# Optimization experiments

Measured on AMD Instinct MI355X. Metric: run time of the kernel, lower is better.

## Reference

```python
import math
import jax
import jax.numpy as jnp
from jax import lax

D_MODEL = 2048
BATCH = 2
SEQ = 8192
DEPTH = 2
DEC_BATCH = 16
DEC_SEQ = 64
PAST_LEN = 4096

CHUNK = 64
Q_BLOCK = 128
N_MIXERS = 2
N_LAYERS_A = (DEPTH + N_MIXERS - 1) // N_MIXERS
N_LAYERS_B = DEPTH // N_MIXERS
HEAD_DIM = 128
N_HEADS_A = D_MODEL // HEAD_DIM
N_KV_A = 4
GROUP_A = N_HEADS_A // N_KV_A
N_IDX_HEADS = 16
IDX_DIM = 128
TOPK_MAX = 256
REL_BUCKETS = 32
REL_MAX_DIST = 128
N_HEADS_B = D_MODEL // HEAD_DIM
D_FF = 4 * D_MODEL
PLE_DIM = 256
LN_EPS = 1e-5
DEEPNORM_ALPHA = (2 * DEPTH) ** 0.25
DEEPNORM_BETA = (8 * DEPTH) ** -0.25
NEG_INF = -1e30
WIDTHS_A = (N_HEADS_A * HEAD_DIM, N_KV_A * HEAD_DIM, N_KV_A * HEAD_DIM,
            N_IDX_HEADS * IDX_DIM, IDX_DIM, N_IDX_HEADS)
SPLIT_A = [sum(WIDTHS_A[:i + 1]) for i in range(len(WIDTHS_A) - 1)]
D_IN_A = sum(WIDTHS_A)
D_IN_B = 3 * N_HEADS_B * HEAD_DIM


def layer_norm(x, g, b):
    xf = x.astype(jnp.float32)
    mu = jnp.mean(xf, axis=-1, keepdims=True)
    var = jnp.mean(jnp.square(xf - mu), axis=-1, keepdims=True)
    y = (xf - mu) * lax.rsqrt(var + LN_EPS)
    return (y * g.astype(jnp.float32) + b.astype(jnp.float32)).astype(x.dtype)


def t5_bucket(rel):
    nb = REL_BUCKETS // 2
    n = -rel
    ret = jnp.where(n < 0, nb, 0)
    n = jnp.abs(n)
    max_exact = nb // 2
    nf = jnp.maximum(n, 1).astype(jnp.float32)
    large = max_exact + (jnp.log(nf / max_exact) / math.log(REL_MAX_DIST / max_exact)
                         * (nb - max_exact)).astype(jnp.int32)
    large = jnp.minimum(large, nb - 1)
    return ret + jnp.where(n < max_exact, n, large)


def dsa_project(x, w_in):
    B, T, _ = x.shape
    q, k, v, qi, ki, wi = jnp.split(x @ w_in, SPLIT_A, axis=-1)
    q = q.reshape(B, T, N_KV_A, GROUP_A, HEAD_DIM)
    k = k.reshape(B, T, N_KV_A, HEAD_DIM)
    v = v.reshape(B, T, N_KV_A, HEAD_DIM)
    qi = qi.reshape(B, T, N_IDX_HEADS, IDX_DIM)
    return q, k, v, qi, ki, wi


def dsa_attend(q, qi, wi, q_pos, k_all, v_all, ki_all, topk, rel_bias):
    B, Tq = q.shape[0], q.shape[1]
    S = k_all.shape[1]
    rel = jax.nn.relu(jnp.einsum('bthd,bsd->bths', qi, ki_all).astype(jnp.float32) * IDX_DIM ** -0.5)
    w = wi.astype(jnp.float32) * N_IDX_HEADS ** -0.5
    score = jnp.einsum('bth,bths->bts', w, rel)
    k_pos = jnp.arange(S, dtype=jnp.int32)
    admissible = (k_pos[None, :] // CHUNK) <= (q_pos[:, None] // CHUNK)
    score = jnp.where(admissible[None], score, NEG_INF)
    _, idx = lax.top_k(score, topk)
    valid = (idx // CHUNK) <= (q_pos[None, :, None] // CHUNK)
    bidx = jnp.arange(B)[:, None, None]
    k_sel = k_all[bidx, idx]
    v_sel = v_all[bidx, idx]
    logits = jnp.einsum('btkgd,btskd->btkgs', q, k_sel).astype(jnp.float32) * HEAD_DIM ** -0.5
    bias = rel_bias[t5_bucket(idx - q_pos[None, :, None])].astype(jnp.float32)
    bias = bias.reshape(B, Tq, topk, N_KV_A, GROUP_A).transpose(0, 1, 3, 4, 2)
    logits = jnp.where(valid[:, :, None, None, :], logits + bias, NEG_INF)
    p = jax.nn.softmax(logits, axis=-1).astype(v_all.dtype)
    o = jnp.einsum('btkgs,btskd->btkgd', p, v_sel)
    return o.reshape(B, Tq, N_HEADS_A * HEAD_DIM)


def to_blocks(a):
    B, T = a.shape[0], a.shape[1]
    return a.reshape((B, T // Q_BLOCK, Q_BLOCK) + a.shape[2:]).swapaxes(0, 1)


def from_blocks(o):
    nblk, B = o.shape[0], o.shape[1]
    return o.swapaxes(0, 1).reshape((B, nblk * Q_BLOCK) + o.shape[3:])


def mixer_a_prompt(x, w_in, w_out, rel_bias):
    B, T, _ = x.shape
    q, k, v, qi, ki, wi = dsa_project(x, w_in)
    topk = min(TOPK_MAX, T // 4)
    starts = jnp.arange(T // Q_BLOCK, dtype=jnp.int32) * Q_BLOCK

    def one_block(args):
        qb, qib, wib, start = args
        q_pos = start + jnp.arange(Q_BLOCK, dtype=jnp.int32)
        return dsa_attend(qb, qib, wib, q_pos, k, v, ki, topk, rel_bias)

    o = from_blocks(lax.map(one_block, (to_blocks(q), to_blocks(qi), to_blocks(wi), starts)))
    return o @ w_out, k, v, ki


def mixer_a_sample(x, cache_k, cache_v, cache_ki, w_in, w_out, rel_bias):
    B, n, _ = x.shape
    P = cache_k.shape[1]
    q, k, v, qi, ki, wi = dsa_project(x, w_in)
    k_all = jnp.concatenate([cache_k, k], axis=1)
    v_all = jnp.concatenate([cache_v, v], axis=1)
    ki_all = jnp.concatenate([cache_ki, ki], axis=1)
    topk = min(TOPK_MAX, (P + n) // 4)
    q_pos = P + jnp.arange(n, dtype=jnp.int32)
    o = dsa_attend(q, qi, wi, q_pos, k_all, v_all, ki_all, topk, rel_bias)
    return o @ w_out, k, v, ki


def sb_project(x, w_in):
    B, T, _ = x.shape
    q, k, v = jnp.split(x @ w_in, 3, axis=-1)
    shp = (B, T, N_HEADS_B, HEAD_DIM)
    return q.reshape(shp), k.reshape(shp), v.reshape(shp)


def sb_attend(q, k_all, v_all, q_pos):
    B, Tq = q.shape[0], q.shape[1]
    S = k_all.shape[1]
    z = jnp.einsum('bthd,bshd->bhts', q, k_all).astype(jnp.float32) * HEAD_DIM ** -0.5
    k_pos = jnp.arange(S, dtype=jnp.int32)
    m = k_pos[None, :] < q_pos[:, None]
    log_1m = jnp.where(m, jax.nn.log_sigmoid(-z), 0.0)
    later = lax.cumsum(log_1m, axis=3, reverse=True) - log_1m
    a = jnp.where(m, jnp.exp(jax.nn.log_sigmoid(z) + later), 0.0).astype(v_all.dtype)
    o = jnp.einsum('bhts,bshd->bthd', a, v_all)
    return o.reshape(B, Tq, N_HEADS_B * HEAD_DIM)


def mixer_b_prompt(x, w_in, w_out):
    B, T, _ = x.shape
    q, k, v = sb_project(x, w_in)
    starts = jnp.arange(T // Q_BLOCK, dtype=jnp.int32) * Q_BLOCK

    def one_block(args):
        qb, start = args
        q_pos = start + jnp.arange(Q_BLOCK, dtype=jnp.int32)
        return sb_attend(qb, k, v, q_pos)

    o = from_blocks(lax.map(one_block, (to_blocks(q), starts)))
    return o @ w_out, k, v


def mixer_b_sample(x, cache_k, cache_v, w_in, w_out):
    B, n, _ = x.shape
    P = cache_k.shape[1]
    q, k, v = sb_project(x, w_in)
    k_all = jnp.concatenate([cache_k, k], axis=1)
    v_all = jnp.concatenate([cache_v, v], axis=1)
    q_pos = P + jnp.arange(n, dtype=jnp.int32)
    o = sb_attend(q, k_all, v_all, q_pos)
    return o @ w_out, k, v


def finish_layer(x, mix, p_i, ln1g, ln1b, ln2g, ln2b, wu, wd, wp, wg):
    x = layer_norm(DEEPNORM_ALPHA * x + mix, ln1g, ln1b)
    h = jnp.square(jax.nn.relu(x @ wu)) @ wd
    x = layer_norm(DEEPNORM_ALPHA * x + h, ln2g, ln2b)
    return x + jax.nn.sigmoid(x @ wg) * (p_i @ wp)


def setup_inputs(seed: int = 0) -> dict:
    key = jax.random.key(seed)
    ks = jax.random.split(key, 22)

    def nrm(k, shape, scale=1.0):
        return jax.random.normal(k, shape, jnp.float32) * scale

    hd_a = N_HEADS_A * HEAD_DIM
    hd_b = N_HEADS_B * HEAD_DIM
    return {
        'x_prompt': nrm(ks[0], (BATCH, SEQ, D_MODEL)),
        'x_sample': nrm(ks[1], (DEC_BATCH, DEC_SEQ, D_MODEL)),
        'cache_k_a': nrm(ks[2], (N_LAYERS_A, DEC_BATCH, PAST_LEN, N_KV_A, HEAD_DIM)),
        'cache_v_a': nrm(ks[3], (N_LAYERS_A, DEC_BATCH, PAST_LEN, N_KV_A, HEAD_DIM)),
        'cache_kidx_a': nrm(ks[4], (N_LAYERS_A, DEC_BATCH, PAST_LEN, IDX_DIM)),
        'cache_k_b': nrm(ks[5], (N_LAYERS_B, DEC_BATCH, PAST_LEN, N_HEADS_B, HEAD_DIM)),
        'cache_v_b': nrm(ks[6], (N_LAYERS_B, DEC_BATCH, PAST_LEN, N_HEADS_B, HEAD_DIM)),
        'p_prompt': nrm(ks[7], (DEPTH, BATCH, SEQ, PLE_DIM)),
        'p_sample': nrm(ks[8], (DEPTH, DEC_BATCH, DEC_SEQ, PLE_DIM)),
        'rel_bias': nrm(ks[9], (REL_BUCKETS, N_HEADS_A), 0.5),
        'w_in_a': nrm(ks[10], (N_LAYERS_A, D_MODEL, D_IN_A), D_MODEL ** -0.5),
        'w_out_a': nrm(ks[11], (N_LAYERS_A, hd_a, D_MODEL), DEEPNORM_BETA * hd_a ** -0.5),
        'w_in_b': nrm(ks[12], (N_LAYERS_B, D_MODEL, D_IN_B), D_MODEL ** -0.5),
        'w_out_b': nrm(ks[13], (N_LAYERS_B, hd_b, D_MODEL), DEEPNORM_BETA * hd_b ** -0.5),
        'ln1_g': 1.0 + nrm(ks[14], (DEPTH, D_MODEL), 0.01),
        'ln1_b': nrm(ks[15], (DEPTH, D_MODEL), 0.01),
        'ln2_g': 1.0 + nrm(ks[16], (DEPTH, D_MODEL), 0.01),
        'ln2_b': nrm(ks[17], (DEPTH, D_MODEL), 0.01),
        'w_up': nrm(ks[18], (DEPTH, D_MODEL, D_FF), D_MODEL ** -0.5),
        'w_down': nrm(ks[19], (DEPTH, D_FF, D_MODEL), DEEPNORM_BETA * D_FF ** -0.5),
        'w_ple': nrm(ks[20], (DEPTH, PLE_DIM, D_MODEL), PLE_DIM ** -0.5),
        'w_ple_gate': nrm(ks[21], (DEPTH, D_MODEL, D_MODEL), D_MODEL ** -0.5),
    }


def reference(x_prompt, x_sample, cache_k_a, cache_v_a, cache_kidx_a, cache_k_b, cache_v_b,
              p_prompt, p_sample, rel_bias, w_in_a, w_out_a, w_in_b, w_out_b,
              ln1_g, ln1_b, ln2_g, ln2_b, w_up, w_down, w_ple, w_ple_gate):
    xp, xs = x_prompt, x_sample
    ka_p, va_p, kia_p, kb_p, vb_p = [], [], [], [], []
    ka_s, va_s, kia_s, kb_s, vb_s = [], [], [], [], []
    for i in range(DEPTH):
        j = i // N_MIXERS
        if i % N_MIXERS == 0:
            mix_p, k_new, v_new, ki_new = mixer_a_prompt(xp, w_in_a[j], w_out_a[j], rel_bias)
            ka_p.append(k_new)
            va_p.append(v_new)
            kia_p.append(ki_new)
            mix_s, k_new, v_new, ki_new = mixer_a_sample(xs, cache_k_a[j], cache_v_a[j], cache_kidx_a[j],
                                                         w_in_a[j], w_out_a[j], rel_bias)
            ka_s.append(k_new)
            va_s.append(v_new)
            kia_s.append(ki_new)
        else:
            mix_p, k_new, v_new = mixer_b_prompt(xp, w_in_b[j], w_out_b[j])
            kb_p.append(k_new)
            vb_p.append(v_new)
            mix_s, k_new, v_new = mixer_b_sample(xs, cache_k_b[j], cache_v_b[j], w_in_b[j], w_out_b[j])
            kb_s.append(k_new)
            vb_s.append(v_new)
        xp = finish_layer(xp, mix_p, p_prompt[i], ln1_g[i], ln1_b[i], ln2_g[i], ln2_b[i],
                          w_up[i], w_down[i], w_ple[i], w_ple_gate[i])
        xs = finish_layer(xs, mix_s, p_sample[i], ln1_g[i], ln1_b[i], ln2_g[i], ln2_b[i],
                          w_up[i], w_down[i], w_ple[i], w_ple_gate[i])
    return (xp, xs,
            jnp.stack(ka_p), jnp.stack(va_p), jnp.stack(kia_p), jnp.stack(kb_p), jnp.stack(vb_p),
            jnp.stack(ka_s), jnp.stack(va_s), jnp.stack(kia_s), jnp.stack(kb_s), jnp.stack(vb_s))
```

## Files before the change

kernel.hip:

```cpp
#include <hip/hip_runtime.h>
#include <cstdio>
#include <cstdint>
#ifndef MK_PER_PHASE
#define MK_PER_PHASE 0
#endif
#ifndef MK_PH_MASK
#define MK_PH_MASK 0xffffffffu
#endif
constexpr int NWAVES = 8, NTHREADS = 512;
constexpr int DM = 2048, SEQ = 8192, MP = 16384, DECB = 16, DECS = 64, MS = 1024, MT = 17408, PAST = 4096, SALL = 4160;
constexpr int NINA = 5264, NINA_PAD = 5376, NINB = 6144, DFF = 8192, PLE = 256, HD = 128, KVW = 512, TOPK = 256;
constexpr float LN_EPS = 1e-5f, ALPHA = 1.41421356237309515f;
constexpr float QK_SCALE = 0.08838834764831845f;
constexpr float WI_SCALE = 0.25f * 0.08838834764831845f;
constexpr int NPH = 19;

constexpr size_t O_Y = 0;
constexpr size_t O_KAP = (size_t)MT * DM, O_VAP = O_KAP + (size_t)MP * KVW, O_KIP = O_VAP + (size_t)MP * KVW;
constexpr size_t O_KBP = O_KIP + (size_t)MP * HD, O_VBP = O_KBP + (size_t)MP * DM;
constexpr size_t O_KAS = O_VBP + (size_t)MP * DM, O_VAS = O_KAS + (size_t)MS * KVW, O_KIS = O_VAS + (size_t)MS * KVW;
constexpr size_t O_KBS = O_KIS + (size_t)MS * HD, O_VBS = O_KBS + (size_t)MS * DM, O_END = O_VBS + (size_t)MS * DM;
static_assert(O_END == 127008768, "d_out layout");

constexpr size_t MiB = 1u << 20;
constexpr size_t WS_CTL = 0, CTL_ZERO_BYTES = 1 * MiB;
constexpr size_t WS_WINA = 2 * MiB, WS_WOUTA = 23 * MiB, WS_WINB = 31 * MiB, WS_WOUTB = 55 * MiB, WS_WUP = 63 * MiB, WS_WDOWN = 127 * MiB, WS_WG = 191 * MiB, WS_WP = 207 * MiB;
constexpr size_t WS_PB = 210 * MiB, WS_XB = 228 * MiB, WS_X1B = 296 * MiB, WS_X2B = 364 * MiB, WS_QB = 432 * MiB, WS_OB = 500 * MiB, WS_QIB = 568 * MiB;
constexpr size_t WS_KAP = 636 * MiB, WS_VAP = 652 * MiB, WS_KAS = 668 * MiB, WS_VAS = 733 * MiB, WS_KIP = 798 * MiB, WS_KIS = 802 * MiB, WS_WI = 819 * MiB;
constexpr size_t WS_IDX = 821 * MiB, WS_CNT = 838 * MiB, WS_RES = 840 * MiB, WS_Y0 = 976 * MiB, WS_PW = 1112 * MiB, WS_H = 1248 * MiB;
constexpr size_t WS_SCP = 1248 * MiB  , WS_SCS = 1760 * MiB, WS_PART = 1778 * MiB  , WS_END = 1842 * MiB;
static_assert(WS_WINA + (size_t)NINA_PAD * DM * 2 <= WS_WOUTA && WS_PB + (size_t)2 * MT * PLE * 2 <= WS_XB && WS_XB + (size_t)MT * DM * 2 <= WS_X1B && WS_KAS + (size_t)DECB * SALL * KVW * 2 <= WS_VAS
              && WS_KIS + (size_t)DECB * SALL * HD * 2 <= WS_WI && WS_WI + (size_t)MT * 16 * 4 <= WS_IDX && WS_IDX + (size_t)MT * TOPK * 4 <= WS_CNT && WS_RES + (size_t)MT * DM * 4 <= WS_Y0
              && WS_H + (size_t)MT * DFF * 2 <= WS_SCS && WS_SCP + (size_t)MP * SEQ * 4 <= WS_SCS && WS_SCS + (size_t)MS * SALL * 4 <= WS_PART && WS_PART + (size_t)8 * MS * DM * 4 <= WS_END, "d_ws map");
constexpr size_t D_VAP = (WS_VAP - WS_KAP) / 2, D_KAS = (WS_KAS - WS_KAP) / 2, D_VAS = (WS_VAS - WS_KAP) / 2, D_KIS = (WS_KIS - WS_KIP) / 2;
constexpr int CW_BAR = 4096;
constexpr int CW_QSC = 8192;

constexpr int RING_BYTES = 135168;
constexpr int LDSCTL_OFF = RING_BYTES, MISC_OFF = LDSCTL_OFF + 320;
constexpr int LDS_BYTES = 147456;
static_assert(MISC_OFF + 128 <= LDS_BYTES, "LDS map");

#define GAS __attribute__((address_space(1)))
#define LAS __attribute__((address_space(3)))
typedef unsigned short bf16;
typedef unsigned v4u __attribute__((ext_vector_type(4)));
typedef unsigned v2u __attribute__((ext_vector_type(2)));
typedef float f32x4 __attribute__((ext_vector_type(4)));
typedef float f32x2 __attribute__((ext_vector_type(2)));
typedef float f32x16 __attribute__((ext_vector_type(16)));
typedef short bf16x8 __attribute__((ext_vector_type(8)));
typedef __bf16 bf16x2_t __attribute__((ext_vector_type(2)));
#define LDS_WAIT() asm volatile("s_waitcnt lgkmcnt(0)" ::: "memory")
#define VM_WAIT() asm volatile("s_waitcnt vmcnt(0)" ::: "memory")
__device__ __forceinline__ unsigned pk2(float lo, float hi) { f32x2 v = {lo, hi}; bf16x2_t b = __builtin_convertvector(v, bf16x2_t); return __builtin_bit_cast(unsigned, b); }
__device__ __forceinline__ float bf_lo(unsigned w) { return __uint_as_float(w << 16); }
__device__ __forceinline__ float bf_hi(unsigned w) { return __uint_as_float(w & 0xffff0000u); }
__device__ __forceinline__ float dot2bf(unsigned a, unsigned b, float c) { return __builtin_amdgcn_fdot2_f32_bf16(__builtin_bit_cast(bf16x2_t, a), __builtin_bit_cast(bf16x2_t, b), c, false); }
// ... 37 lines not shown
        _Pragma("unroll") for (int bj = 0; bj < 2; ++bj) { const int cl = bj * HALF + wc * 32 + 8 * fq; const f32x4 v0 = acc[ai][bj][m][0], v1 = acc[ai][bj][m][1]; __VA_ARGS__ } asm volatile("" ::: "memory"); }

struct EpiInA {
    static constexpr bool PERM = true, AFTER_DRAIN = false;
    bf16_t *Q, *QI, *KAP, *KIP; float* WI; float* out;
    __device__ __forceinline__ void operator()(const f32x4 (&acc)[2][2][4][2], const Unit& u, int wr, int wc, int fr, int fq) const {
        const int pn = u.pn; const bool samp = u.pm >= 64;
        float* fb = nullptr; bf16_t* bb; int ld; bool remap = false;
        if (pn < 8) { bb = Q + pn * BM; ld = ::DM; }
        else if (pn < 12) { const bool isv = pn >= 10; const int c0 = (pn & 1) * BM; ld = ::KVW; remap = samp;
            fb = out + (samp ? (isv ? ::O_VAS : ::O_KAS) - (size_t)::MP * ::KVW : (isv ? ::O_VAP : ::O_KAP)) + c0;
            bb = KAP + (samp ? (isv ? ::D_VAS : ::D_KAS) : (isv ? ::D_VAP : (size_t)0)) + c0; }
        else if (pn < 20) { bb = QI + (pn - 12) * BM; ld = ::DM; }
        else { ld = ::HD; remap = samp; fb = out + (samp ? ::O_KIS - (size_t)::MP * ::HD : ::O_KIP); bb = KIP + (samp ? ::D_KIS : (size_t)0); }
        PG8_EPI_LOOP(
            const int rs = row - ::MP; const size_t brow = remap ? ((size_t)(rs >> 6) * ::SALL + ::PAST + (rs & 63)) : (size_t)row;
            if (pn == 20 && cl >= 128) { if (cl < 144) st_f32x8(WI + (size_t)row * 16 + (cl - 128), v0 * ::WI_SCALE, v1 * ::WI_SCALE); }
            else { if (fb) st_f32x8(fb + (size_t)row * ld + cl, v0, v1); st_bf16x8(bb + brow * ld + cl, v0, v1); }
        )
    }
};
struct EpiInB {
    static constexpr bool PERM = true, AFTER_DRAIN = false;
    bf16_t* Q; float* out;
    __device__ __forceinline__ void operator()(const f32x4 (&acc)[2][2][4][2], const Unit& u, int wr, int wc, int fr, int fq) const {
        const int pn = u.pn; const bool samp = u.pm >= 64;
        PG8_EPI_LOOP(
            if (pn < 8) st_bf16x8(Q + (size_t)row * ::DM + pn * BM + cl, v0, v1);
            else { const bool isv = pn >= 16; const int c = (pn - (isv ? 16 : 8)) * BM + cl;
                float* of = out + (samp ? (isv ? ::O_VBS : ::O_KBS) + (size_t)(row - ::MP) * ::DM : (isv ? ::O_VBP : ::O_KBP) + (size_t)row * ::DM) + c; st_f32x8(of, v0, v1); }
        )
    }
};
struct EpiResid {
    static constexpr bool PERM = true, AFTER_DRAIN = false;
    const float* x; float* RES;
    __device__ __forceinline__ void operator()(const f32x4 (&acc)[2][2][4][2], const Unit& u, int wr, int wc, int fr, int fq) const {
        const int pn = u.pn;
        PG8_EPI_LOOP_F(
            const size_t off = (size_t)row * ::DM + pn * BM + cl; const f32x4 x0 = *(const f32x4*)(x + off), x1 = *(const f32x4*)(x + off + 4);
            st_f32x8(RES + off, x0 * ::ALPHA + v0, x1 * ::ALPHA + v1);
        )
    }
};
struct EpiPart {
    static constexpr bool PERM = true, AFTER_DRAIN = false;
    float* PART;
    __device__ __forceinline__ void operator()(const f32x4 (&acc)[2][2][4][2], const Unit& u, int wr, int wc, int fr, int fq) const {
        const int pn = u.pn; float* base = PART + (size_t)u.ks * ::MS * ::DM;
        PG8_EPI_LOOP( st_f32x8(base + (size_t)(row - ::MP) * ::DM + pn * BM + cl, v0, v1); )
    }
};
struct SplitOrder {
// ... 344 lines not shown
            for (int g = 0; g < 4; ++g) *(f32x4*)(sp + 8 * g) = (f32x4){acc[4 * g], acc[4 * g + 1], acc[4 * g + 2], acc[4 * g + 3]};
        }
        __syncthreads();
    }
}

__device__ __forceinline__ unsigned tokey(float f) { const unsigned u = __float_as_uint(f); return (u & 0x80000000u) ? ~u : (u | 0x80000000u); }
__device__ __forceinline__ void select_phase(const Ctx& C, const float* SCP, const float* SCS, int* IDX, int* CNT) {
    LAS unsigned* hist = (LAS unsigned*)(C.lds + C.wave * 1024);
    const int lane = C.lane; const unsigned long long ltm = (1ull << lane) - 1ull;
    for (int row = C.gw; row < MT; row += C.NGW) {
        int n; const float* sc;
        if (row < MP) { const int t = row & (SEQ - 1); n = 64 * ((t >> 6) + 1); sc = SCP + (size_t)row * SEQ; } else { n = SALL; sc = SCS + (size_t)(row - MP) * SALL; }
        int* ip = IDX + (size_t)row * TOPK;
        if (n <= TOPK) {
#pragma unroll
            for (int k = 0; k < 4; ++k) { const int i = lane + 64 * k; ip[i] = (i < n) ? i : 0; }
            if (lane == 0) CNT[row] = n;
            continue;
        }
        v4u kreg[32];
#pragma unroll
        for (int it = 0; it < 32; ++it) { kreg[it] = (v4u){0u, 0u, 0u, 0u};
            if (it * 256 < n) { if (it * 256 + lane * 4 < n) { const f32x4 v = *(const f32x4*)(sc + it * 256 + lane * 4); kreg[it] = (v4u){tokey(v.x), tokey(v.y), tokey(v.z), tokey(v.w)}; } } }
        unsigned prefix = 0u, mask = 0u, krem = TOPK;
        for (int pass = 0; pass < 4; ++pass) {
            const int shift = 24 - 8 * pass;
            *(LAS v4u*)(hist + 4 * lane) = (v4u){0u, 0u, 0u, 0u};
            LDS_WAIT();
#pragma unroll
            for (int it = 0; it < 32; ++it) if (it * 256 < n) {
#pragma unroll
                for (int e = 0; e < 4; ++e) { const unsigned key = kreg[it][e]; if ((key & mask) == prefix && it * 256 + lane * 4 < n) __hip_atomic_fetch_add(hist + ((key >> shift) & 255u), 1u, __ATOMIC_RELAXED, __HIP_MEMORY_SCOPE_WORKGROUP); } }
            LDS_WAIT();
            const v4u hc = *(const LAS v4u*)(hist + 4 * lane);
            const unsigned tot = hc.x + hc.y + hc.z + hc.w; unsigned x = tot;
#pragma unroll
            for (int o = 1; o < 64; o <<= 1) { const unsigned y = __shfl_down(x, o); if (lane + o < 64) x += y; }
            const unsigned a3 = x - tot, a2 = a3 + hc.w, a1 = a2 + hc.z, a0 = a1 + hc.y;
            int fe = -1; unsigned fa = 0u;
            if (a3 < krem && krem <= a3 + hc.w) { fe = 3; fa = a3; } else if (a2 < krem && krem <= a2 + hc.z) { fe = 2; fa = a2; }
            else if (a1 < krem && krem <= a1 + hc.y) { fe = 1; fa = a1; } else if (a0 < krem && krem <= a0 + hc.x) { fe = 0; fa = a0; }
            const unsigned long long bal = __ballot(fe >= 0); const int src = bal ? (__ffsll((long long)bal) - 1) : 0;
            const unsigned d = (unsigned)__shfl(4 * lane + fe, src), above = (unsigned)__shfl((int)fa, src);
            krem -= above; prefix |= d << shift; mask |= 0xffu << shift;
        }
        int outc = 0, eqs = 0;
#pragma unroll
        for (int it = 0; it < 32; ++it) if (it * 256 < n) {
            const bool inr = it * 256 + lane * 4 < n;
            bool eq[4], sel[4];
#pragma unroll
            for (int e = 0; e < 4; ++e) { eq[e] = inr && kreg[it][e] == prefix; sel[e] = inr && kreg[it][e] > prefix; }
            const unsigned long long anyeq = __ballot(eq[0] || eq[1] || eq[2] || eq[3]);
            if (anyeq) {
                const int mine = (int)eq[0] + (int)eq[1] + (int)eq[2] + (int)eq[3];
                int below = 0, total = 0;
#pragma unroll
                for (int e = 0; e < 4; ++e) { const unsigned long long bb = __ballot(eq[e]); below += __popcll(bb & ltm); total += __popcll(bb); }
                int r = eqs + below;
#pragma unroll
                for (int e = 0; e < 4; ++e) { if (eq[e]) { if ((unsigned)r < krem) sel[e] = true; ++r; } }
                eqs += total; (void)mine;
            }
#pragma unroll
            for (int e = 0; e < 4; ++e) { const unsigned long long sb = __ballot(sel[e]); const int pos = outc + __popcll(sb & ltm); if (sel[e] && pos < TOPK) ip[pos] = it * 256 + lane * 4 + e; outc += __popcll(sb); }
        }
        if (lane == 0) CNT[row] = outc < TOPK ? outc : TOPK;
    }
}

__device__ __forceinline__ int t5_bucket(int n  ) {
    const int ret = (n < 0) ? 16 : 0; n = n < 0 ? -n : n;
    if (n < 8) return ret + n;
    const int lg = 31 - __builtin_clz((unsigned)(n * n));
    const int large = 2 + lg; return ret + (large < 15 ? large : 15);
// ... 71 lines not shown
    v4u st = (v4u){0u, 0u, 0u, 0u};
#pragma unroll
    for (int hq = 0; hq < 4; ++hq) { unsigned pk[4];
#pragma unroll
        for (int i = 0; i < 4; ++i) { float x = o[hq][i].x, y = o[hq][i].y; x += __shfl_xor(x, 16); x += __shfl_xor(x, 32); y += __shfl_xor(y, 16); y += __shfl_xor(y, 32); pk[i] = pk2(x, y); }
        if (ks == hq) st = (v4u){pk[0], pk[1], pk[2], pk[3]}; }
    *(v4u*)(OB + (size_t)row * DM + (4 * g + ks) * HD + 8 * dc) = st;
    LDS_WAIT();
}
__device__ __forceinline__ void sattn_phase(const Ctx& C, const float* rel_bias, const bf16* QB, const bf16* KAP, const bf16* VAP, const bf16* KAS, const bf16* VAS, const int* IDX, const int* CNT, bf16* OB) {
    LAS float* biasl = (LAS float*)C.lds;
    LAS int* idxl = (LAS int*)(C.lds + 2048 + C.wave * 5120); LAS float* lg = (LAS float*)(C.lds + 2048 + C.wave * 5120 + 1024);
    if (C.tid < 512) biasl[C.tid] = rel_bias[C.tid];
    __syncthreads();
    const int x8 = C.bx & 7, g = x8 & 3, par = x8 >> 2, wi = (C.bx >> 3) * NWAVES + C.wave, nw = (C.G >> 3) * NWAVES;
    for (int k = wi; k < SEQ + 512; k += nw) {
        if (k < SEQ) { const int row = par * SEQ + k;
            sattn_task(row, g, k, KAP + (size_t)par * SEQ * KVW + g * HD, VAP + (size_t)par * SEQ * KVW + g * HD, CNT[row], IDX + (size_t)row * TOPK, QB, OB, idxl, lg, biasl, C.lane); }
        else { const int j = k - SEQ, b = 2 * (j >> 6) + par, i = j & 63, row = MP + b * DECS + i;
            sattn_task(row, g, PAST + i, KAS + (size_t)b * SALL * KVW + g * HD, VAS + (size_t)b * SALL * KVW + g * HD, CNT[row], IDX + (size_t)row * TOPK, QB, OB, idxl, lg, biasl, C.lane); }
    }
}

constexpr int VT_PITCH = 72;
__device__ __forceinline__ bf16x8 pack8(const f32x4& a, const f32x4& b) { v4u w; w.x = pk2(a.x, a.y); w.y = pk2(a.z, a.w); w.z = pk2(b.x, b.y); w.w = pk2(b.z, b.w); return __builtin_bit_cast(bf16x8, w); }
__device__ __forceinline__ const float* sb_rowp(bool samp, int b, int s, int h, const float* newp, const float* cache) {
    if (!samp) return newp + (size_t)(b * SEQ + s) * DM + h * HD;
    if (s < PAST) return cache + ((size_t)(b * PAST + s) * 16 + h) * HD;
    return newp + (size_t)(b * DECS + (s - PAST)) * DM + h * HD;
}
__device__ __forceinline__ void sb_task(bool samp, int b, int h, int qpos0, int r0, const bf16* QB, const float* knew, const float* vnew, const float* kcache, const float* vcache, bf16* OB, LAS unsigned char* vt, int lane) {
    const int q = lane & 31, hh = lane >> 5;
    bf16x8 qf[8];
    { const bf16* qp = QB + (size_t)(r0 + q) * DM + h * HD + 8 * hh;
#pragma unroll
      for (int kk = 0; kk < 8; ++kk) qf[kk] = *(const bf16x8*)(qp + 16 * kk); }
    f32x16 O[4];
#pragma unroll
    for (int db = 0; db < 4; ++db)
#pragma unroll
        for (int r = 0; r < 16; ++r) O[db][r] = 0.f;
    float R = 1.f; const int t = qpos0 + q;
    for (int kt = qpos0 >> 5; kt >= 0; --kt) {
        const float* kb = sb_rowp(samp, b, 32 * kt, h, knew, kcache); const float* vb = sb_rowp(samp, b, 32 * kt, h, vnew, vcache);
        f32x16 c;
#pragma unroll
        for (int r = 0; r < 16; ++r) c[r] = 0.f;
        { const float* kl = kb + (size_t)q * DM + 8 * hh;
#pragma unroll
          for (int kk = 0; kk < 8; ++kk) { const f32x4 a = *(const f32x4*)(kl + 16 * kk), bq = *(const f32x4*)(kl + 16 * kk + 4); c = MFMA32(pack8(a, bq), qf[kk], c); } }
        { const int d4 = lane & 31, kq = lane >> 5;
#pragma unroll
          for (int i = 0; i < 8; ++i) { const int kp = kq + 2 * i; const float* v0p = vb + (size_t)(2 * kp) * DM + 4 * d4; const f32x4 va = *(const f32x4*)v0p, vb2 = *(const f32x4*)(v0p + DM);
#pragma unroll
              for (int e = 0; e < 4; ++e) *(LAS unsigned*)(vt + (4 * d4 + e) * VT_PITCH + 4 * kp) = pk2(va[e], vb2[e]); } }
        float om[16], be[16];
#pragma unroll
        for (int r = 0; r < 16; ++r) { const int s = 32 * kt + crow(r, hh); const float z = c[r] * QK_SCALE; const float a = __expf(-__builtin_fabsf(z)); const float rr = __builtin_amdgcn_rcpf(1.0f + a), ar = a * rr;
            const bool m = s < t; const float beta = z > 0.f ? rr : ar, omb = z > 0.f ? ar : rr; om[r] = m ? omb : 1.f; be[r] = m ? beta : 0.f; }
        float pg[4], pp[4], tt[4];
#pragma unroll
        for (int gi = 0; gi < 4; ++gi) { pg[gi] = (om[4 * gi] * om[4 * gi + 1]) * (om[4 * gi + 2] * om[4 * gi + 3]); pp[gi] = __shfl_xor(pg[gi], 32); tt[gi] = pg[gi] * pp[gi]; }
        float SB[4]; SB[3] = 1.f; SB[2] = tt[3]; SB[1] = tt[3] * tt[2]; SB[0] = SB[1] * tt[1];
        float A[16];
#pragma unroll
        for (int gi = 0; gi < 4; ++gi) { const float s3 = R * SB[gi] * (hh == 0 ? pp[gi] : 1.f), s2 = s3 * om[4 * gi + 3], s1 = s2 * om[4 * gi + 2], s0 = s1 * om[4 * gi + 1];
            A[4 * gi + 3] = be[4 * gi + 3] * s3; A[4 * gi + 2] = be[4 * gi + 2] * s2; A[4 * gi + 1] = be[4 * gi + 1] * s1; A[4 * gi] = be[4 * gi] * s0; }
        R = R * (SB[0] * tt[0]);
        bf16x8 pf[2];
#pragma unroll
        for (int s = 0; s < 2; ++s) { v4u w; w.x = pk2(A[8 * s], A[8 * s + 1]); w.y = pk2(A[8 * s + 2], A[8 * s + 3]); w.z = pk2(A[8 * s + 4], A[8 * s + 5]); w.w = pk2(A[8 * s + 6], A[8 * s + 7]); pf[s] = __builtin_bit_cast(bf16x8, w); }
        LDS_WAIT();
#pragma unroll
        for (int db = 0; db < 4; ++db)
#pragma unroll
            for (int s = 0; s < 2; ++s) { const LAS unsigned char* ap = vt + (32 * db + q) * VT_PITCH + (16 * s + 4 * hh) * 2; const v2u lo = *(const LAS v2u*)ap, hi2 = *(const LAS v2u*)(ap + 16);
                v4u w; w.x = lo.x; w.y = lo.y; w.z = hi2.x; w.w = hi2.y; O[db] = MFMA32(__builtin_bit_cast(bf16x8, w), pf[s], O[db]); }
        LDS_WAIT();
        if (__all(R == 0.f)) break;
    }
#pragma unroll
    for (int db = 0; db < 4; ++db)
#pragma unroll
        for (int rg = 0; rg < 4; ++rg) { v2u w; w.x = pk2(O[db][4 * rg], O[db][4 * rg + 1]); w.y = pk2(O[db][4 * rg + 2], O[db][4 * rg + 3]);
            *(v2u*)(OB + (size_t)(r0 + q) * DM + h * HD + 32 * db + 8 * rg + 4 * hh) = w; }
}
__device__ __forceinline__ void sbattn_phase(const Ctx& C, const bf16* QB, float* out, const float* kcache, const float* vcache, bf16* OB) {
    LAS unsigned char* vt = C.lds + C.wave * 9216;
    for (int id = C.gw; id < 8192 + 512; id += C.NGW) {
        if (id < 8192) { const int b = id >> 12, h = (id >> 8) & 15, qt = id & 255; sb_task(false, b, h, qt * 32, b * SEQ + qt * 32, QB, out + O_KBP, out + O_VBP, kcache, vcache, OB, vt, C.lane); }
        else { const int j = id - 8192, b = j >> 5, h = (j >> 1) & 15, hf = j & 1; sb_task(true, b, h, PAST + 32 * hf, MP + b * DECS + 32 * hf, QB, out + O_KBS, out + O_VBS, kcache, vcache, OB, vt, C.lane); }
    }
}

struct Args { const float* in[22]; float* out; unsigned char* ws; int ph_lo, ph_hi; };
__global__ void __launch_bounds__(NTHREADS, 2) mk_fwd(Args args) {
    extern __shared__ __attribute__((aligned(16))) unsigned char lds_raw[];
    Ctx C;
    C.lds = (LAS unsigned char*)lds_raw; C.MISC = (volatile LAS unsigned*)(C.lds + MISC_OFF);
    C.tid = threadIdx.x; C.lane = C.tid & 63; C.wave = __builtin_amdgcn_readfirstlane(C.tid >> 6);
    C.G = gridDim.x; C.bx = blockIdx.x; C.gw = C.bx * NWAVES + C.wave; C.NGW = C.G * NWAVES;
    unsigned char* ws = args.ws; unsigned* ctl = (unsigned*)(ws + WS_CTL); float* out = args.out;
    for (int u = C.tid; u < (LDS_BYTES - LDSCTL_OFF) / 4; u += NTHREADS) ((LAS unsigned*)(C.lds + LDSCTL_OFF))[u] = 0u;
    __syncthreads();
    XcdBarrier bar; bar.bar = ctl + CW_BAR; bar.x = 0; bar.st = nullptr;
    if (!MK_PER_PHASE) bar = xcd_barrier_post(ctl + CW_BAR, C.MISC + 8);
    const int lo = args.ph_lo, hi = args.ph_hi;
#define IN(k) (lo <= (k) && (k) < hi)
#define PH_ON(k) ((MK_PH_MASK >> (k)) & 1u)
#define SEAM(k) do { if (!MK_PER_PHASE && IN(k) && IN((k) + 1)) xcd_barrier(bar); } while (0)
    const float *x_prompt = args.in[0], *x_sample = args.in[1], *cache_k_a = args.in[2], *cache_v_a = args.in[3], *cache_kidx_a = args.in[4], *cache_k_b = args.in[5], *cache_v_b = args.in[6];
    const float *p_prompt = args.in[7], *p_sample = args.in[8], *rel_bias = args.in[9], *w_in_a = args.in[10], *w_out_a = args.in[11], *w_in_b = args.in[12], *w_out_b = args.in[13];
    const float *ln1_g = args.in[14], *ln1_b = args.in[15], *ln2_g = args.in[16], *ln2_b = args.in[17], *w_up = args.in[18], *w_down = args.in[19], *w_ple = args.in[20], *w_ple_gate = args.in[21];
    bf16 *WINA = (bf16*)(ws + WS_WINA), *WOUTA = (bf16*)(ws + WS_WOUTA), *WINB = (bf16*)(ws + WS_WINB), *WOUTB = (bf16*)(ws + WS_WOUTB), *WUP = (bf16*)(ws + WS_WUP), *WDOWN = (bf16*)(ws + WS_WDOWN), *WG = (bf16*)(ws + WS_WG), *WP = (bf16*)(ws + WS_WP);
    bf16 *PB = (bf16*)(ws + WS_PB), *XB = (bf16*)(ws + WS_XB), *X1B = (bf16*)(ws + WS_X1B), *X2B = (bf16*)(ws + WS_X2B), *QB = (bf16*)(ws + WS_QB), *OB = (bf16*)(ws + WS_OB), *QIB = (bf16*)(ws + WS_QIB);
    bf16 *KAP = (bf16*)(ws + WS_KAP), *VAP = (bf16*)(ws + WS_VAP), *KAS = (bf16*)(ws + WS_KAS), *VAS = (bf16*)(ws + WS_VAS), *KIP = (bf16*)(ws + WS_KIP), *KIS = (bf16*)(ws + WS_KIS), *HB = (bf16*)(ws + WS_H);
    float *WI = (float*)(ws + WS_WI), *RES = (float*)(ws + WS_RES), *Y0 = (float*)(ws + WS_Y0), *PW = (float*)(ws + WS_PW), *SCP = (float*)(ws + WS_SCP), *SCS = (float*)(ws + WS_SCS), *PART = (float*)(ws + WS_PART);
    int *IDX = (int*)(ws + WS_IDX), *CNT = (int*)(ws + WS_CNT);

    if (IN(0)) for (int rep_ = 0; rep_ < NREP(2); ++rep_) {
        transpose_job(C, w_in_a, DM, NINA, NINA_PAD, WINA); transpose_job(C, w_out_a, DM, DM, DM, WOUTA); transpose_job(C, w_in_b, DM, NINB, NINB, WINB); transpose_job(C, w_out_b, DM, DM, DM, WOUTB);
        for (int l = 0; l < 2; ++l) { transpose_job(C, w_up + (size_t)l * DM * DFF, DM, DFF, DFF, WUP + (size_t)l * DFF * DM); transpose_job(C, w_down + (size_t)l * DFF * DM, DFF, DM, DM, WDOWN + (size_t)l * DM * DFF);
            transpose_job(C, w_ple_gate + (size_t)l * DM * DM, DM, DM, DM, WG + (size_t)l * DM * DM); transpose_job(C, w_ple + (size_t)l * PLE * DM, PLE, DM, DM, WP + (size_t)l * DM * PLE); }
        cvt_job(C, x_prompt, XB, 1, MP * DM, 0, 0); cvt_job(C, x_sample, XB + (size_t)MP * DM, 1, MS * DM, 0, 0);
        for (int l = 0; l < 2; ++l) { cvt_job(C, p_prompt + (size_t)l * MP * PLE, PB + (size_t)l * MT * PLE, 1, MP * PLE, 0, 0); cvt_job(C, p_sample + (size_t)l * MS * PLE, PB + (size_t)l * MT * PLE + (size_t)MP * PLE, 1, MS * PLE, 0, 0); }
        cvt_job(C, cache_k_a, KAS, DECB, PAST * KVW, (size_t)PAST * KVW, (size_t)SALL * KVW); cvt_job(C, cache_v_a, VAS, DECB, PAST * KVW, (size_t)PAST * KVW, (size_t)SALL * KVW);
        cvt_job(C, cache_kidx_a, KIS, DECB, PAST * HD, (size_t)PAST * HD, (size_t)SALL * HD);
    }
    SEAM(0);
#define LAYER_BODY(l) do { \
        const int pb = (l == 0) ? 5 : 13; \
        if (l == 0) { \
            if (IN(1) && PH_ON(1)) { pg8::Gemm g{XB, WINA, MT, NINA_PAD, DM, DM}; pg8::StaticOrder S; S.init(MT, NINA_PAD, C.G, C.bx); \
                pg8::EpiInA E{QB, QIB, KAP, KIP, WI, out}; \
                pg8::gemm_phase<pg8::EpiInA, pg8::StaticOrder, true, true>(C.lds, g, S, E); if (NREP(0) > 1) { pg8::gemm_phase<pg8::EpiInA, pg8::StaticOrder, true, true>(C.lds, g, S, E); } } \
            SEAM(1); \
            if (IN(2) && PH_ON(2)) for (int rep_ = 0; rep_ < NREP2(1, 4); ++rep_) scores_phase(C, ctl + CW_QSC + 64 * rep_, QIB, KIP, KIS, WI, SCP, SCS); \
            SEAM(2); \
            if (IN(3) && PH_ON(3)) for (int rep_ = 0; rep_ < NREP2(1, 5); ++rep_) select_phase(C, SCP, SCS, IDX, CNT); \
            SEAM(3); \
            if (IN(4) && PH_ON(4)) for (int rep_ = 0; rep_ < NREP2(1, 6); ++rep_) sattn_phase(C, rel_bias, QB, KAP, VAP, KAS, VAS, IDX, CNT, OB); \
            SEAM(4); \
        } else { \
            if (IN(11) && PH_ON(11)) { pg8::Gemm g{XB, WINB, MT, NINB, DM, DM}; pg8::StaticOrder S; S.init(MT, NINB, C.G, C.bx); \
                pg8::EpiInB E{QB, out}; \
                pg8::gemm_phase<pg8::EpiInB, pg8::StaticOrder, true, true>(C.lds, g, S, E); if (NREP(0) > 1) { pg8::gemm_phase<pg8::EpiInB, pg8::StaticOrder, true, true>(C.lds, g, S, E); } } \
            SEAM(11); \
            if (IN(12) && PH_ON(12)) for (int rep_ = 0; rep_ < NREP(3); ++rep_) sbattn_phase(C, QB, out, cache_k_b, cache_v_b, OB); \
            SEAM(12); \
        } \
        if (IN(pb) && PH_ON(pb)) { \
            { pg8::Gemm g{OB, l == 0 ? WOUTA : WOUTB, MP, DM, DM, DM}; pg8::StaticOrder S; S.init(MP, DM, C.G, C.bx); pg8::EpiResid E{l == 0 ? x_prompt : Y0, RES}; \
              GEMM2X((pg8::gemm_phase<pg8::EpiResid, pg8::StaticOrder, true, true>(C.lds, g, S, E))); } \
            { int ksl = 256; asm volatile("" : "+s"(ksl)); pg8::Gemm g{OB, l == 0 ? WOUTA : WOUTB, MT, DM, ksl, DM}; pg8::SplitOrder S{C.G, C.bx}; pg8::EpiPart E{PART}; \
              GEMM2X((pg8::gemm_phase<pg8::EpiPart, pg8::SplitOrder, true, true>(C.lds, g, S, E))); } } \
        SEAM(pb); \
        if (IN(pb + 1) && PH_ON(pb + 1)) ln_phase(C, RES, X1B, ln1_g + l * DM, ln1_b + l * DM, l == 0 ? x_sample - (size_t)MP * DM : Y0, PART); \
        SEAM(pb + 1); \
        if (IN(pb + 2) && PH_ON(pb + 2)) { pg8::Gemm g{X1B, WUP + (size_t)l * DFF * DM, MT, DFF, DM, DM}; pg8::StaticOrder S; S.init(MT, DFF, C.G, C.bx); \
            pg8::EpiSqRelu E{HB}; \
            GEMM2X((pg8::gemm_phase<pg8::EpiSqRelu, pg8::StaticOrder, true, true>(C.lds, g, S, E))); } \
        SEAM(pb + 2); \
        if (IN(pb + 3) && PH_ON(pb + 3)) { \
            { pg8::Gemm g{HB, WDOWN + (size_t)l * DM * DFF, MP, DM, DFF, DFF}; pg8::StaticOrder S; S.init(MP, DM, C.G, C.bx); pg8::EpiResid E{RES, RES}; \
              if (NREP(0) > 1) { pg8::EpiResid E2{RES, PW}; pg8::gemm_phase<pg8::EpiResid, pg8::StaticOrder, true, true>(C.lds, g, S, E2); } \
              pg8::gemm_phase<pg8::EpiResid, pg8::StaticOrder, true, true>(C.lds, g, S, E); } \
            { int ksl = 1024; asm volatile("" : "+s"(ksl)); pg8::Gemm g{HB, WDOWN + (size_t)l * DM * DFF, MT, DM, ksl, DFF}; pg8::SplitOrder S{C.G, C.bx}; pg8::EpiPart E{PART}; \
              GEMM2X((pg8::gemm_phase<pg8::EpiPart, pg8::SplitOrder, true, true>(C.lds, g, S, E))); } } \
        SEAM(pb + 3); \
        if (IN(pb + 4) && PH_ON(pb + 4)) ln_phase(C, RES, X2B, ln2_g + l * DM, ln2_b + l * DM, RES, PART); \
        SEAM(pb + 4); \
// ... 44 lines not shown
```

Measured before the change: 6.277 ms.

## Stage stick-breaking K/V as bf16 copies, prefetch tiles, use transpose LDS reads

The layer-1 input projection epilogue now also writes bf16 copies of K and V into reused workspace regions. The stick-breaking attention phase reads these instead of the fp32 outputs and converts on the fly. It prefetches the next key tile into registers, stores V row-major in LDS and reads it back with ds_read_tr16 transposing loads, and claims tasks through a dynamic atomic queue that runs the decode tasks first. The select phase also drops per-element bounds checks, which relies on zero-padded keys never being selected. This adds extra bf16 stores and register pressure, and overlays buffers that must not be live simultaneously.

```diff
diff --git a/kernel.hip b/kernel.hip
--- a/kernel.hip
+++ b/kernel.hip
@@ -32,8 +32,12 @@
 static_assert(WS_WINA + (size_t)NINA_PAD * DM * 2 <= WS_WOUTA && WS_PB + (size_t)2 * MT * PLE * 2 <= WS_XB && WS_XB + (size_t)MT * DM * 2 <= WS_X1B && WS_KAS + (size_t)DECB * SALL * KVW * 2 <= WS_VAS
               && WS_KIS + (size_t)DECB * SALL * HD * 2 <= WS_WI && WS_WI + (size_t)MT * 16 * 4 <= WS_IDX && WS_IDX + (size_t)MT * TOPK * 4 <= WS_CNT && WS_RES + (size_t)MT * DM * 4 <= WS_Y0
               && WS_H + (size_t)MT * DFF * 2 <= WS_SCS && WS_SCP + (size_t)MP * SEQ * 4 <= WS_SCS && WS_SCS + (size_t)MS * SALL * 4 <= WS_PART && WS_PART + (size_t)8 * MS * DM * 4 <= WS_END, "d_ws map");
+constexpr size_t WS_KBB = WS_QIB, WS_VBB = WS_KAP;
+static_assert(WS_VBB + (size_t)MT * DM * 2 <= WS_KIP, "VBB overlay");
+constexpr size_t D_VBB = (WS_VBB - WS_KBB) / 2;
 constexpr size_t D_VAP = (WS_VAP - WS_KAP) / 2, D_KAS = (WS_KAS - WS_KAP) / 2, D_VAS = (WS_VAS - WS_KAP) / 2, D_KIS = (WS_KIS - WS_KIP) / 2;
 constexpr int CW_BAR = 4096;
+constexpr int CW_QSB = 8448;
 constexpr int CW_QSC = 8192;
 
 constexpr int RING_BYTES = 135168;
@@ -117,13 +121,15 @@
 };
 struct EpiInB {
     static constexpr bool PERM = true, AFTER_DRAIN = false;
-    bf16_t* Q; float* out;
+    bf16_t* Q; bf16_t* KBB; float* out;
     __device__ __forceinline__ void operator()(const f32x4 (&acc)[2][2][4][2], const Unit& u, int wr, int wc, int fr, int fq) const {
-        const int pn = u.pn; const bool samp = u.pm >= 64;
+        const int pn = u.pn; const bool samp = u.pm >= 64; const bool isv = pn >= 16;
+        float* fb = nullptr; bf16_t* bb;
+        if (pn < 8) bb = Q + pn * BM;
+        else { const int c0 = (pn & 7) * BM; bb = KBB + (isv ? ::D_VBB : (size_t)0) + c0; fb = out + (samp ? (isv ? ::O_VBS : ::O_KBS) - (size_t)::MP * ::DM : (isv ? ::O_VBP : ::O_KBP)) + c0; }
         PG8_EPI_LOOP(
-            if (pn < 8) st_bf16x8(Q + (size_t)row * ::DM + pn * BM + cl, v0, v1);
-            else { const bool isv = pn >= 16; const int c = (pn - (isv ? 16 : 8)) * BM + cl;
-                float* of = out + (samp ? (isv ? ::O_VBS : ::O_KBS) + (size_t)(row - ::MP) * ::DM : (isv ? ::O_VBP : ::O_KBP) + (size_t)row * ::DM) + c; st_f32x8(of, v0, v1); }
+            if (fb) st_f32x8(fb + (size_t)row * ::DM + cl, v0, v1);
+            st_bf16x8(bb + (size_t)row * ::DM + cl, v0, v1);
         )
     }
 };
@@ -514,16 +520,16 @@
         v4u kreg[32];
 #pragma unroll
         for (int it = 0; it < 32; ++it) { kreg[it] = (v4u){0u, 0u, 0u, 0u};
-            if (it * 256 < n) { if (it * 256 + lane * 4 < n) { const f32x4 v = *(const f32x4*)(sc + it * 256 + lane * 4); kreg[it] = (v4u){tokey(v.x), tokey(v.y), tokey(v.z), tokey(v.w)}; } } }
+            if ((it >> 2) * 1024 < n) { if (it * 256 + lane * 4 < n) { const f32x4 v = *(const f32x4*)(sc + it * 256 + lane * 4); kreg[it] = (v4u){tokey(v.x), tokey(v.y), tokey(v.z), tokey(v.w)}; } } }
         unsigned prefix = 0u, mask = 0u, krem = TOPK;
         for (int pass = 0; pass < 4; ++pass) {
             const int shift = 24 - 8 * pass;
             *(LAS v4u*)(hist + 4 * lane) = (v4u){0u, 0u, 0u, 0u};
             LDS_WAIT();
 #pragma unroll
-            for (int it = 0; it < 32; ++it) if (it * 256 < n) {
-#pragma unroll
-                for (int e = 0; e < 4; ++e) { const unsigned key = kreg[it][e]; if ((key & mask) == prefix && it * 256 + lane * 4 < n) __hip_atomic_fetch_add(hist + ((key >> shift) & 255u), 1u, __ATOMIC_RELAXED, __HIP_MEMORY_SCOPE_WORKGROUP); } }
+            for (int it = 0; it < 32; ++it) if ((it >> 2) * 1024 < n) {
+#pragma unroll
+                for (int e = 0; e < 4; ++e) { const unsigned key = kreg[it][e]; if ((key & mask) == prefix) __hip_atomic_fetch_add(hist + ((key >> shift) & 255u), 1u, __ATOMIC_RELAXED, __HIP_MEMORY_SCOPE_WORKGROUP); } }
             LDS_WAIT();
             const v4u hc = *(const LAS v4u*)(hist + 4 * lane);
             const unsigned tot = hc.x + hc.y + hc.z + hc.w; unsigned x = tot;
@@ -539,11 +545,10 @@
         }
         int outc = 0, eqs = 0;
 #pragma unroll
-        for (int it = 0; it < 32; ++it) if (it * 256 < n) {
-            const bool inr = it * 256 + lane * 4 < n;
+        for (int it = 0; it < 32; ++it) if ((it >> 2) * 1024 < n) {
             bool eq[4], sel[4];
 #pragma unroll
-            for (int e = 0; e < 4; ++e) { eq[e] = inr && kreg[it][e] == prefix; sel[e] = inr && kreg[it][e] > prefix; }
+            for (int e = 0; e < 4; ++e) { eq[e] = kreg[it][e] == prefix; sel[e] = kreg[it][e] > prefix; }
             const unsigned long long anyeq = __ballot(eq[0] || eq[1] || eq[2] || eq[3]);
             if (anyeq) {
                 const int mine = (int)eq[0] + (int)eq[1] + (int)eq[2] + (int)eq[3];
@@ -661,14 +666,10 @@
     }
 }
 
-constexpr int VT_PITCH = 72;
+constexpr int VT_PITCH = 320, SB_NTASK = 8192 + 512;
+typedef short v4i16_t __attribute__((ext_vector_type(4)));
 __device__ __forceinline__ bf16x8 pack8(const f32x4& a, const f32x4& b) { v4u w; w.x = pk2(a.x, a.y); w.y = pk2(a.z, a.w); w.z = pk2(b.x, b.y); w.w = pk2(b.z, b.w); return __builtin_bit_cast(bf16x8, w); }
-__device__ __forceinline__ const float* sb_rowp(bool samp, int b, int s, int h, const float* newp, const float* cache) {
-    if (!samp) return newp + (size_t)(b * SEQ + s) * DM + h * HD;
-    if (s < PAST) return cache + ((size_t)(b * PAST + s) * 16 + h) * HD;
-    return newp + (size_t)(b * DECS + (s - PAST)) * DM + h * HD;
-}
-__device__ __forceinline__ void sb_task(bool samp, int b, int h, int qpos0, int r0, const bf16* QB, const float* knew, const float* vnew, const float* kcache, const float* vcache, bf16* OB, LAS unsigned char* vt, int lane) {
+__device__ __forceinline__ void sb_task(bool samp, int b, int h, int qpos0, int r0, const bf16* QB, const bf16* KBB, const bf16* VBB, const float* kcache, const float* vcache, bf16* OB, LAS unsigned char* vt, int lane) {
     const int q = lane & 31, hh = lane >> 5;
     bf16x8 qf[8];
     { const bf16* qp = QB + (size_t)(r0 + q) * DM + h * HD + 8 * hh;
@@ -680,19 +681,39 @@
 #pragma unroll
         for (int r = 0; r < 16; ++r) O[db][r] = 0.f;
     float R = 1.f; const int t = qpos0 + q;
+    const int vkey = lane >> 1, vch0 = (lane & 1) * 8;
+    const int rowbase = samp ? (MP + b * DECS - PAST) : b * SEQ;
+    bf16x8 kf[8]; v4u vr[8]; bool have = false;
     for (int kt = qpos0 >> 5; kt >= 0; --kt) {
-        const float* kb = sb_rowp(samp, b, 32 * kt, h, knew, kcache); const float* vb = sb_rowp(samp, b, 32 * kt, h, vnew, vcache);
+        const bool f32t = samp && (32 * kt < PAST);
+        if (f32t) {
+            const float* kl = kcache + ((size_t)(b * PAST + 32 * kt + q) * 16 + h) * HD + 8 * hh;
+#pragma unroll
+            for (int kk = 0; kk < 8; ++kk) { const f32x4 a = *(const f32x4*)(kl + 16 * kk), bq = *(const f32x4*)(kl + 16 * kk + 4); kf[kk] = pack8(a, bq); }
+#pragma unroll
+            for (int i = 0; i < 8; ++i) { const float* vl = vcache + ((size_t)(b * PAST + 32 * kt + vkey) * 16 + h) * HD + 8 * (vch0 + i); const f32x4 a = *(const f32x4*)vl, bq = *(const f32x4*)(vl + 4); vr[i] = __builtin_bit_cast(v4u, pack8(a, bq)); }
+        } else if (!have) {
+            const bf16* kl = KBB + (size_t)(rowbase + 32 * kt + q) * DM + h * HD + 8 * hh;
+#pragma unroll
+            for (int kk = 0; kk < 8; ++kk) kf[kk] = *(const bf16x8*)(kl + 16 * kk);
+#pragma unroll
+            for (int i = 0; i < 8; ++i) vr[i] = *(const v4u*)(VBB + (size_t)(rowbase + 32 * kt + vkey) * DM + h * HD + 8 * (vch0 + i));
+        }
+#pragma unroll
+        for (int i = 0; i < 8; ++i) *(LAS v4u*)(vt + vkey * VT_PITCH + 16 * (vch0 + i)) = vr[i];
         f32x16 c;
 #pragma unroll
         for (int r = 0; r < 16; ++r) c[r] = 0.f;
-        { const float* kl = kb + (size_t)q * DM + 8 * hh;
-#pragma unroll
-          for (int kk = 0; kk < 8; ++kk) { const f32x4 a = *(const f32x4*)(kl + 16 * kk), bq = *(const f32x4*)(kl + 16 * kk + 4); c = MFMA32(pack8(a, bq), qf[kk], c); } }
-        { const int d4 = lane & 31, kq = lane >> 5;
-#pragma unroll
-          for (int i = 0; i < 8; ++i) { const int kp = kq + 2 * i; const float* v0p = vb + (size_t)(2 * kp) * DM + 4 * d4; const f32x4 va = *(const f32x4*)v0p, vb2 = *(const f32x4*)(v0p + DM);
-#pragma unroll
-              for (int e = 0; e < 4; ++e) *(LAS unsigned*)(vt + (4 * d4 + e) * VT_PITCH + 4 * kp) = pk2(va[e], vb2[e]); } }
+#pragma unroll
+        for (int kk = 0; kk < 8; ++kk) c = MFMA32(kf[kk], qf[kk], c);
+        have = false;
+        if (kt > 0 && !(samp && (32 * (kt - 1) < PAST))) { have = true;
+            const bf16* kl = KBB + (size_t)(rowbase + 32 * (kt - 1) + q) * DM + h * HD + 8 * hh;
+#pragma unroll
+            for (int kk = 0; kk < 8; ++kk) kf[kk] = *(const bf16x8*)(kl + 16 * kk);
+#pragma unroll
+            for (int i = 0; i < 8; ++i) vr[i] = *(const v4u*)(VBB + (size_t)(rowbase + 32 * (kt - 1) + vkey) * DM + h * HD + 8 * (vch0 + i));
+        }
         float om[16], be[16];
 #pragma unroll
         for (int r = 0; r < 16; ++r) { const int s = 32 * kt + crow(r, hh); const float z = c[r] * QK_SCALE; const float a = __expf(-__builtin_fabsf(z)); const float rr = __builtin_amdgcn_rcpf(1.0f + a), ar = a * rr;
@@ -709,12 +730,14 @@
         bf16x8 pf[2];
 #pragma unroll
         for (int s = 0; s < 2; ++s) { v4u w; w.x = pk2(A[8 * s], A[8 * s + 1]); w.y = pk2(A[8 * s + 2], A[8 * s + 3]); w.z = pk2(A[8 * s + 4], A[8 * s + 5]); w.w = pk2(A[8 * s + 6], A[8 * s + 7]); pf[s] = __builtin_bit_cast(bf16x8, w); }
-        LDS_WAIT();
-#pragma unroll
-        for (int db = 0; db < 4; ++db)
-#pragma unroll
-            for (int s = 0; s < 2; ++s) { const LAS unsigned char* ap = vt + (32 * db + q) * VT_PITCH + (16 * s + 4 * hh) * 2; const v2u lo = *(const LAS v2u*)ap, hi2 = *(const LAS v2u*)(ap + 16);
-                v4u w; w.x = lo.x; w.y = lo.y; w.z = hi2.x; w.w = hi2.y; O[db] = MFMA32(__builtin_bit_cast(bf16x8, w), pf[s], O[db]); }
+        { const int i16 = lane & 15, qq = i16 >> 2, pq = i16 & 3, blk = (lane >> 4) & 1;
+          LAS unsigned char* vb0 = vt + (4 * hh + qq) * VT_PITCH + (16 * blk + 4 * pq) * 2;
+#pragma unroll
+          for (int db = 0; db < 4; ++db)
+#pragma unroll
+              for (int s = 0; s < 2; ++s) { LAS unsigned char* ap = vb0 + (16 * s) * VT_PITCH + 64 * db;
+                  const v4i16_t lo = __builtin_amdgcn_ds_read_tr16_b64_v4i16((LAS v4i16_t*)ap), hi2 = __builtin_amdgcn_ds_read_tr16_b64_v4i16((LAS v4i16_t*)(ap + 8 * VT_PITCH));
+                  const bf16x8 af = __builtin_shufflevector(lo, hi2, 0, 1, 2, 3, 4, 5, 6, 7); O[db] = MFMA32(af, pf[s], O[db]); } }
         LDS_WAIT();
         if (__all(R == 0.f)) break;
     }
@@ -724,11 +747,14 @@
         for (int rg = 0; rg < 4; ++rg) { v2u w; w.x = pk2(O[db][4 * rg], O[db][4 * rg + 1]); w.y = pk2(O[db][4 * rg + 2], O[db][4 * rg + 3]);
             *(v2u*)(OB + (size_t)(r0 + q) * DM + h * HD + 32 * db + 8 * rg + 4 * hh) = w; }
 }
-__device__ __forceinline__ void sbattn_phase(const Ctx& C, const bf16* QB, float* out, const float* kcache, const float* vcache, bf16* OB) {
-    LAS unsigned char* vt = C.lds + C.wave * 9216;
-    for (int id = C.gw; id < 8192 + 512; id += C.NGW) {
-        if (id < 8192) { const int b = id >> 12, h = (id >> 8) & 15, qt = id & 255; sb_task(false, b, h, qt * 32, b * SEQ + qt * 32, QB, out + O_KBP, out + O_VBP, kcache, vcache, OB, vt, C.lane); }
-        else { const int j = id - 8192, b = j >> 5, h = (j >> 1) & 15, hf = j & 1; sb_task(true, b, h, PAST + 32 * hf, MP + b * DECS + 32 * hf, QB, out + O_KBS, out + O_VBS, kcache, vcache, OB, vt, C.lane); }
+__device__ __forceinline__ void sbattn_phase(const Ctx& C, unsigned* qhead, const bf16* QB, const bf16* KBB, const bf16* VBB, const float* kcache, const float* vcache, bf16* OB) {
+    LAS unsigned char* vt = C.lds + C.wave * (32 * VT_PITCH);
+    int id = 0; if (C.lane == 0) id = (int)__hip_atomic_fetch_add(qhead, 1u, RLX_AGENT); id = __builtin_amdgcn_readfirstlane(id);
+    while (id < SB_NTASK) {
+        int nid = 0; if (C.lane == 0) nid = (int)__hip_atomic_fetch_add(qhead, 1u, RLX_AGENT);
+        if (id < 512) { const int b = id >> 5, h = (id >> 1) & 15, hf = id & 1; sb_task(true, b, h, PAST + 32 * hf, MP + b * DECS + 32 * hf, QB, KBB, VBB, kcache, vcache, OB, vt, C.lane); }
+        else { const int j = id - 512, b = j >> 12, h = (j >> 8) & 15, qt = j & 255; sb_task(false, b, h, qt * 32, b * SEQ + qt * 32, QB, KBB, VBB, kcache, vcache, OB, vt, C.lane); }
+        id = __builtin_amdgcn_readfirstlane(nid);
     }
 }
 
@@ -753,7 +779,7 @@
     const float *ln1_g = args.in[14], *ln1_b = args.in[15], *ln2_g = args.in[16], *ln2_b = args.in[17], *w_up = args.in[18], *w_down = args.in[19], *w_ple = args.in[20], *w_ple_gate = args.in[21];
     bf16 *WINA = (bf16*)(ws + WS_WINA), *WOUTA = (bf16*)(ws + WS_WOUTA), *WINB = (bf16*)(ws + WS_WINB), *WOUTB = (bf16*)(ws + WS_WOUTB), *WUP = (bf16*)(ws + WS_WUP), *WDOWN = (bf16*)(ws + WS_WDOWN), *WG = (bf16*)(ws + WS_WG), *WP = (bf16*)(ws + WS_WP);
     bf16 *PB = (bf16*)(ws + WS_PB), *XB = (bf16*)(ws + WS_XB), *X1B = (bf16*)(ws + WS_X1B), *X2B = (bf16*)(ws + WS_X2B), *QB = (bf16*)(ws + WS_QB), *OB = (bf16*)(ws + WS_OB), *QIB = (bf16*)(ws + WS_QIB);
-    bf16 *KAP = (bf16*)(ws + WS_KAP), *VAP = (bf16*)(ws + WS_VAP), *KAS = (bf16*)(ws + WS_KAS), *VAS = (bf16*)(ws + WS_VAS), *KIP = (bf16*)(ws + WS_KIP), *KIS = (bf16*)(ws + WS_KIS), *HB = (bf16*)(ws + WS_H);
+    bf16 *KAP = (bf16*)(ws + WS_KAP), *VAP = (bf16*)(ws + WS_VAP), *KAS = (bf16*)(ws + WS_KAS), *VAS = (bf16*)(ws + WS_VAS), *KIP = (bf16*)(ws + WS_KIP), *KIS = (bf16*)(ws + WS_KIS), *HB = (bf16*)(ws + WS_H), *KBB = (bf16*)(ws + WS_KBB), *VBB = (bf16*)(ws + WS_VBB);
     float *WI = (float*)(ws + WS_WI), *RES = (float*)(ws + WS_RES), *Y0 = (float*)(ws + WS_Y0), *PW = (float*)(ws + WS_PW), *SCP = (float*)(ws + WS_SCP), *SCS = (float*)(ws + WS_SCS), *PART = (float*)(ws + WS_PART);
     int *IDX = (int*)(ws + WS_IDX), *CNT = (int*)(ws + WS_CNT);
 
@@ -782,10 +808,10 @@
             SEAM(4); \
         } else { \
             if (IN(11) && PH_ON(11)) { pg8::Gemm g{XB, WINB, MT, NINB, DM, DM}; pg8::StaticOrder S; S.init(MT, NINB, C.G, C.bx); \
-                pg8::EpiInB E{QB, out}; \
+                pg8::EpiInB E{QB, KBB, out}; \
                 pg8::gemm_phase<pg8::EpiInB, pg8::StaticOrder, true, true>(C.lds, g, S, E); if (NREP(0) > 1) { pg8::gemm_phase<pg8::EpiInB, pg8::StaticOrder, true, true>(C.lds, g, S, E); } } \
             SEAM(11); \
-            if (IN(12) && PH_ON(12)) for (int rep_ = 0; rep_ < NREP(3); ++rep_) sbattn_phase(C, QB, out, cache_k_b, cache_v_b, OB); \
+            if (IN(12) && PH_ON(12)) for (int rep_ = 0; rep_ < NREP(3); ++rep_) sbattn_phase(C, ctl + CW_QSB + 64 * rep_, QB, KBB, VBB, cache_k_b, cache_v_b, OB); \
             SEAM(12); \
         } \
         if (IN(pb) && PH_ON(pb)) { \
```

Result: no change. 6.227 ms (-0.8%).
